# Performance work log

Measured on AMD Instinct MI355X. Metric: run time of the kernel, lower is better.

The kernel has to match this reference:

```python
"""One inference step (prompt + sample groups) of a 4-layer hybrid decoder trunk.

Each layer (sandwich RMSNorm around both sub-layers):
  h = RMSNorm_pre_mix(x)
  z = h @ w_in   (single combined input projection, columns partitioned as
                  [pool a (512) | sgu u (1024) | sgu v (1024) | gate_a (1024) | gate_b (1024)])
  branch A (multi-scale causal pooling, 4 channel groups of 128, windows 2/4/8/16):
      p = per_group_linear(trailing_mean_w(a) - a) * pool_scale ; A = p @ w_branch_a
  branch B (chunked causal spatial gating, 8 head groups of 128 channels, chunks of 128):
      u, v = gelu(.) ; v = LayerNorm(v) ; B = (u * (tril(W_s[h]) v + b_s[h])) @ w_branch_b
  m = sigmoid(gate_a) * A + sigmoid(gate_b) * B
  x = x + RMSNorm_post_mix(m @ w_out)
  x = x + RMSNorm_post_ffn(relu(RMSNorm_pre_ffn(x) @ w_up)^2 @ w_down)

Inputs:
  x_prompt   (BATCH, SEQ, D_MODEL)            positions 0..SEQ-1
  x_sample   (DEC_BATCH, DEC_SEQ, D_MODEL)    positions PAST_LEN..PAST_LEN+DEC_SEQ-1
  state_pool (DEPTH, DEC_BATCH, POOL_BUF, WIDTH_A)  last 15 pooling-input rows per layer
  weights stacked over a leading DEPTH axis.
Outputs (tuple):
  y_prompt          (BATCH, SEQ, D_MODEL)
  y_sample          (DEC_BATCH, DEC_SEQ, D_MODEL)
  state_pool_prompt (DEPTH, BATCH, POOL_BUF, WIDTH_A)      last 15 pooling-input rows left by the prompt
  state_pool_sample (DEPTH, DEC_BATCH, POOL_BUF, WIDTH_A)  updated last 15 pooling-input rows of the sample group
  state_v_sample    (DEPTH, DEC_BATCH, DEC_SEQ, WIDTH_B)    normalised v rows of the new (open) 128-chunk
"""
import jax, jax.numpy as jnp
from jax import lax

D_MODEL = 1024
BATCH = 8
SEQ = 2048
DEPTH = 4
DEC_BATCH = 128
DEC_SEQ = 8
PAST_LEN = 16384

POOL_WINDOWS = (2, 4, 8, 16)
N_POOL_GROUPS = len(POOL_WINDOWS)
POOL_GROUP_DIM = D_MODEL // 8
WIDTH_A = N_POOL_GROUPS * POOL_GROUP_DIM
POOL_BUF = max(POOL_WINDOWS) - 1
CHUNK = 128
N_SGU_HEADS = 8
SGU_HEAD_DIM = D_MODEL // N_SGU_HEADS
WIDTH_B = N_SGU_HEADS * SGU_HEAD_DIM
D_FF = 4 * D_MODEL
D_IN = WIDTH_A + 2 * WIDTH_B + 2 * D_MODEL
EPS = 1e-6


def rmsnorm(x, g):
    xf = x.astype(jnp.float32)
    y = xf * lax.rsqrt(jnp.mean(xf * xf, axis=-1, keepdims=True) + EPS)
    return (y * g.astype(jnp.float32)).astype(x.dtype)


def layernorm(x, g, b):
    xf = x.astype(jnp.float32)
    mu = jnp.mean(xf, axis=-1, keepdims=True)
    xc = xf - mu
    y = xc * lax.rsqrt(jnp.mean(xc * xc, axis=-1, keepdims=True) + EPS)
    return (y * g.astype(jnp.float32) + b.astype(jnp.float32)).astype(x.dtype)


def pool_mixer(a, buf, start_pos, w_pg, pool_scale):
    """a: (B, T, WIDTH_A) pooling input; buf: (B, POOL_BUF, WIDTH_A) previous rows.
    Trailing causal mean over w positions (count = number of valid positions) minus the token."""
    bsz, t_len, _ = a.shape
    ext = jnp.concatenate([buf, a], axis=1)
    cs = jnp.cumsum(ext.astype(jnp.float32), axis=1)
    cs = jnp.pad(cs, ((0, 0), (1, 0), (0, 0)))
    pos = start_pos + jnp.arange(t_len)
    hi = cs[:, POOL_BUF + 1:POOL_BUF + 1 + t_len]
    means = []
    for g, w in enumerate(POOL_WINDOWS):
        sl = slice(g * POOL_GROUP_DIM, (g + 1) * POOL_GROUP_DIM)
        lo = cs[:, POOL_BUF + 1 - w:POOL_BUF + 1 - w + t_len, sl]
        cnt = jnp.minimum(w, pos + 1).astype(jnp.float32)[None, :, None]
        means.append((hi[..., sl] - lo) / cnt)
    d = (jnp.concatenate(means, axis=-1) - a.astype(jnp.float32)).astype(a.dtype)
    d = d.reshape(bsz, t_len, N_POOL_GROUPS, POOL_GROUP_DIM)
    y = jnp.einsum('btgc,gcd->btgd', d, w_pg).reshape(bsz, t_len, WIDTH_A) * pool_scale
    return y, ext[:, -POOL_BUF:]


def spatial_gating(u, v, w_s, b_s, ln_g, ln_b):
    """u, v: (B, T, WIDTH_B); chunks of CHUNK positions starting at a 128-aligned position.
    Returns u * (tril(W_s[h]) LN(v) + b_s[h]) and the normalised v rows."""
    bsz, t_len, _ = v.shape
    v = layernorm(v, ln_g, ln_b)
    n_chunks = -(-t_len // CHUNK)
    pad = n_chunks * CHUNK - t_len
    vp = jnp.pad(v, ((0, 0), (0, pad), (0, 0))).reshape(bsz, n_chunks, CHUNK, N_SGU_HEADS, SGU_HEAD_DIM)
    mask = jnp.tril(jnp.ones((CHUNK, CHUNK), dtype=bool))
    wm = jnp.where(mask[None], w_s, jnp.zeros((), w_s.dtype))
    s = jnp.einsum('hts,bnshd->bnthd', wm, vp) + b_s.T[None, None, :, :, None]
    s = s.reshape(bsz, n_chunks * CHUNK, WIDTH_B)[:, :t_len]
    return u * s, v


def layer(x, buf, start_pos, w_in, w_pg, pool_scale, w_s, b_s, ln_g, ln_b,
          w_ba, w_bb, w_out, w_up, w_down, g_pre_mix, g_post_mix, g_pre_ffn, g_post_ffn):
    h = rmsnorm(x, g_pre_mix)
    z = h @ w_in
    c0 = WIDTH_A
    c1 = c0 + WIDTH_B
    c2 = c1 + WIDTH_B
    c3 = c2 + D_MODEL
    a, u, v, ga, gb = z[..., :c0], z[..., c0:c1], z[..., c1:c2], z[..., c2:c3], z[..., c3:]
    ya, new_buf = pool_mixer(a, buf, start_pos, w_pg, pool_scale)
    yb, v_rows = spatial_gating(jax.nn.gelu(u), jax.nn.gelu(v), w_s, b_s, ln_g, ln_b)
    m = jax.nn.sigmoid(ga) * (ya @ w_ba) + jax.nn.sigmoid(gb) * (yb @ w_bb)
    x = x + rmsnorm(m @ w_out, g_post_mix)
    f = jnp.square(jax.nn.relu(rmsnorm(x, g_pre_ffn) @ w_up)) @ w_down
    x = x + rmsnorm(f, g_post_ffn)
    return x, new_buf, v_rows


def setup_inputs(seed: int = 0) -> dict:
    key = jax.random.key(seed)
    ks = jax.random.split(key, 24)
    f32 = jnp.float32

    def nrm(k, shape, scale):
        return jax.random.normal(k, shape, f32) * scale

    return {
        "x_prompt": nrm(ks[0], (BATCH, SEQ, D_MODEL), 1.0),
        "x_sample": nrm(ks[1], (DEC_BATCH, DEC_SEQ, D_MODEL), 1.0),
        "state_pool": nrm(ks[2], (DEPTH, DEC_BATCH, POOL_BUF, WIDTH_A), 1.0),
        "w_in": nrm(ks[3], (DEPTH, D_MODEL, D_IN), D_MODEL ** -0.5),
        "w_pool_grp": nrm(ks[4], (DEPTH, N_POOL_GROUPS, POOL_GROUP_DIM, POOL_GROUP_DIM), POOL_GROUP_DIM ** -0.5),
        "pool_scale": 1.0 + nrm(ks[5], (DEPTH, WIDTH_A), 0.1),
        "w_spatial": nrm(ks[6], (DEPTH, N_SGU_HEADS, CHUNK, CHUNK), 0.1),
        "b_spatial": 1.0 + nrm(ks[7], (DEPTH, N_SGU_HEADS, CHUNK), 0.1),
        "ln_v_g": 1.0 + nrm(ks[8], (DEPTH, WIDTH_B), 0.05),
        "ln_v_b": nrm(ks[9], (DEPTH, WIDTH_B), 0.02),
        "w_branch_a": nrm(ks[10], (DEPTH, WIDTH_A, D_MODEL), WIDTH_A ** -0.5),
        "w_branch_b": nrm(ks[11], (DEPTH, WIDTH_B, D_MODEL), WIDTH_B ** -0.5),
        "w_out": nrm(ks[12], (DEPTH, D_MODEL, D_MODEL), D_MODEL ** -0.5),
        "w_up": nrm(ks[13], (DEPTH, D_MODEL, D_FF), D_MODEL ** -0.5),
        "w_down": nrm(ks[14], (DEPTH, D_FF, D_MODEL), D_FF ** -0.5),
        "g_pre_mix": 1.0 + nrm(ks[15], (DEPTH, D_MODEL), 0.05),
        "g_post_mix": 1.0 + nrm(ks[16], (DEPTH, D_MODEL), 0.05),
        "g_pre_ffn": 1.0 + nrm(ks[17], (DEPTH, D_MODEL), 0.05),
        "g_post_ffn": 1.0 + nrm(ks[18], (DEPTH, D_MODEL), 0.05),
    }


def reference(x_prompt, x_sample, state_pool, w_in, w_pool_grp, pool_scale, w_spatial, b_spatial,
              ln_v_g, ln_v_b, w_branch_a, w_branch_b, w_out, w_up, w_down,
              g_pre_mix, g_post_mix, g_pre_ffn, g_post_ffn):
    xp = x_prompt
    xs = x_sample
    buf_p0 = jnp.zeros((xp.shape[0], POOL_BUF, WIDTH_A), xp.dtype)
    pool_p, pool_s, v_s = [], [], []
    for l in range(DEPTH):
        params = (w_in[l], w_pool_grp[l], pool_scale[l], w_spatial[l], b_spatial[l], ln_v_g[l], ln_v_b[l],
                  w_branch_a[l], w_branch_b[l], w_out[l], w_up[l], w_down[l],
                  g_pre_mix[l], g_post_mix[l], g_pre_ffn[l], g_post_ffn[l])
        xp, bp, _ = layer(xp, buf_p0, 0, *params)
        xs, bs, vs = layer(xs, state_pool[l], PAST_LEN, *params)
        pool_p.append(bp)
        pool_s.append(bs)
        v_s.append(vs)
    state_pool_prompt = jnp.stack(pool_p)
    state_pool_sample = jnp.stack(pool_s)
    state_v_sample = jnp.stack(v_s)
    return (xp, xs, state_pool_prompt, state_pool_sample, state_v_sample)
```

## Files before the change

kernel.hip:

```cpp
#include <hip/hip_runtime.h>
#include <hip/hip_cooperative_groups.h>
#include <cstdio>
namespace cg = cooperative_groups;

#ifndef MK_NOHOOK
#define MK_NOHOOK 0
#endif
#ifndef MK_SMASK
#define MK_SMASK 511
#endif
#define LAS __attribute__((address_space(3)))
typedef unsigned short bf16_t;
typedef short bf16x8 __attribute__((ext_vector_type(8)));
typedef float f32x4 __attribute__((ext_vector_type(4)));
typedef float f32x2 __attribute__((ext_vector_type(2)));
typedef unsigned u32x4 __attribute__((ext_vector_type(4)));
typedef unsigned u32x2 __attribute__((ext_vector_type(2)));

namespace {
constexpr int MP = 16384, MS = 1024, M = MP + MS;
constexpr int D = 1024, DIN = 4608, DFF = 4096, DEPTH = 4, WA = 512;
constexpr int KAB = 1536;
constexpr float EPS = 1e-6f;
constexpr size_t MiB = 1u << 20;
constexpr size_t WBLK = 31 * MiB;
constexpr size_t WOFF_IN = 0, WOFF_AB = 9 * MiB, WOFF_OUT = 12 * MiB, WOFF_UP = 14 * MiB, WOFF_DN = 22 * MiB, WOFF_SP = 30 * MiB;
constexpr size_t WS_XB = 62 * MiB;
constexpr size_t OUT_MSCR = 34 * MiB;
constexpr size_t WS_BIG = 96 * MiB, BIG_BLK = 2 * MiB;
constexpr size_t SEG_B = 512 * 1024;
constexpr size_t WS_AF = 232 * MiB, AF_BLK = 512 * 1024;
constexpr size_t WS_DY = 266 * MiB, DY_BLK = 768 * 1024;
constexpr size_t WS_RSA = 317 * MiB, WS_RSB = 317 * MiB + 128 * 1024, WS_LNP = 318 * MiB;
constexpr size_t WS_BAR = 321 * MiB, BAR_CNT_OFF = 65536, CTL_BYTES = 1 * MiB, WS_END = 322 * MiB;
enum { C_X = 0, C_G1 = 1, C_MIX = 2, C_G2 = 3, C_G3 = 4, C_R1 = 5, C_G4 = 6, C_G5 = 7, C_G1S = 8 };
constexpr int NPANEL = 68;
constexpr size_t OUT_X = 0, OUT_PP = (size_t)M * D, OUT_PS = OUT_PP + (size_t)DEPTH * 8 * 15 * WA, OUT_VS = OUT_PS + (size_t)DEPTH * 128 * 15 * WA;
constexpr int LDS_BYTES = 147456;

__device__ __forceinline__ unsigned cvt_pk_bf16(float lo, float hi) { unsigned r; asm volatile("v_cvt_pk_bf16_f32 %0, %1, %2" : "=v"(r) : "v"(lo), "v"(hi)); return r; }
template <int OFF> __device__ __forceinline__ void st16_wt(const void* sbase, unsigned voff, u32x4 v) {
    const __amdgpu_buffer_rsrc_t r = __builtin_amdgcn_make_buffer_rsrc((void*)sbase, 0, 0x40000000, 0x00020000); __builtin_amdgcn_raw_buffer_store_b128(v, r, voff + OFF, 0, 16); }
__device__ __forceinline__ void st8b_wt(const void* sbase, unsigned voff, u32x2 v) {
    const __amdgpu_buffer_rsrc_t r = __builtin_amdgcn_make_buffer_rsrc((void*)sbase, 0, 0x40000000, 0x00020000); __builtin_amdgcn_raw_buffer_store_b64(v, r, voff, 0, 16); }
__device__ __forceinline__ void st8_wt(void* p, f32x2 v) { asm volatile("global_store_dwordx2 %0, %1, off sc1" :: "v"(p), "v"(v) : "memory"); }
__device__ __forceinline__ float bf_lo(unsigned w) { return __uint_as_float(w << 16); }
__device__ __forceinline__ float bf_hi(unsigned w) { return __uint_as_float(w & 0xffff0000u); }
__device__ __forceinline__ float sigmoidf_(float x) { return __builtin_amdgcn_rcpf(1.0f + __builtin_amdgcn_exp2f(-1.44269504f * x)); }
__device__ __forceinline__ float gelu_tanh(float x) { const float y = 1.5957691216f * (x + 0.044715f * x * x * x); return x * sigmoidf_(y); }
__device__ __forceinline__ int lane_id() { int x; asm volatile("v_mbcnt_lo_u32_b32 %0, -1, 0\n\tv_mbcnt_hi_u32_b32 %0, -1, %0" : "=v"(x)); return x; }
__device__ __forceinline__ int launder_v(int x) { asm volatile("" : "+v"(x)); return x; }
__device__ __forceinline__ float shfl_xor_l(float v, int o, int lane) { return __int_as_float(__builtin_amdgcn_ds_bpermute(4 * (lane ^ o), __float_as_int(v))); }
__device__ __forceinline__ float wave_sum(float v, int lane) {
#pragma unroll
    for (int o = 1; o < 64; o <<= 1) v += shfl_xor_l(v, o, lane);
    return v;
}

// ... 41 lines not shown
        if (nloc == 0u) { xcd_barrier_complete(bar, b.x, nloc, nx); b.st[0] = nloc; b.st[1] = nx; }
        const unsigned old = xb_add(&bar[XB_XSUB(b.x)], 1u);
        const unsigned gen = old / nloc;
        if (old + 1u == (gen + 1u) * nloc) {
            __builtin_amdgcn_fence(__ATOMIC_RELEASE, "agent");
            asm volatile("s_waitcnt vmcnt(0)" ::: "memory");
            const unsigned og = xb_add(&bar[XB_TOP], 1u);
            const unsigned tg = og / nx;
            if (og + 1u == (tg + 1u) * nx) xb_add(&bar[XB_TOPGEN], 1u);
            else XB_SPIN(xb_ld(&bar[XB_TOPGEN]) == tg, bar);
            __builtin_amdgcn_fence(__ATOMIC_ACQUIRE, "agent");
            xb_add(&bar[XB_XGEN(b.x)], 1u);
            asm volatile("s_waitcnt vmcnt(0)" ::: "memory");
        } else {
            XB_SPIN(xb_ld(&bar[XB_XGEN(b.x)]) == gen, bar);
            __builtin_amdgcn_fence(__ATOMIC_ACQUIRE, "agent");
            asm volatile("s_waitcnt vmcnt(0)" ::: "memory");
        }
    }
    __syncthreads();
}

struct Dep { unsigned* cl; unsigned* tmo; const unsigned* prevmix; const unsigned* prep; unsigned nprep; };
__device__ __forceinline__ unsigned* cnt_ptr(unsigned char* ws, int l, int stage) { return (unsigned*)(ws + WS_BAR + BAR_CNT_OFF) + (size_t)((l * 9 + stage) * NPANEL) * 64; }
__device__ __forceinline__ void dep_wait1(const unsigned* w, unsigned need, unsigned* tmo, int tid) {
    unsigned polls = 0;
    while ((unsigned)__builtin_amdgcn_readfirstlane(__hip_atomic_load(w, __ATOMIC_RELAXED, __HIP_MEMORY_SCOPE_AGENT)) < need) {
        if ((++polls & 255u) == 0u) { if (__builtin_amdgcn_readfirstlane(__hip_atomic_load(tmo, __ATOMIC_RELAXED, __HIP_MEMORY_SCOPE_AGENT)) != 0u) break;
            if (polls > (1u << 17)) { if (tid == 0) __hip_atomic_store(tmo, 1u, __ATOMIC_RELAXED, __HIP_MEMORY_SCOPE_AGENT); break; } }
        __builtin_amdgcn_s_sleep(2); }
}
__device__ __forceinline__ void dep_wait(const unsigned* w, unsigned need, unsigned* tmo, int tid) {
    if (tid < 64) { dep_wait1(w, need, tmo, tid); __builtin_amdgcn_fence(__ATOMIC_ACQUIRE, "agent"); asm volatile("s_waitcnt vmcnt(0)" ::: "memory"); }
    asm volatile("" ::: "memory"); __builtin_amdgcn_s_barrier(); asm volatile("" ::: "memory");
}
__device__ __forceinline__ void dep_wait2(const unsigned* w0, const unsigned* w1, unsigned need, unsigned* tmo, int tid) {
    if (tid < 64) { dep_wait1(w0, need, tmo, tid); dep_wait1(w1, need, tmo, tid); __builtin_amdgcn_fence(__ATOMIC_ACQUIRE, "agent"); asm volatile("s_waitcnt vmcnt(0)" ::: "memory"); }
    asm volatile("" ::: "memory"); __builtin_amdgcn_s_barrier(); asm volatile("" ::: "memory");
}
template <class Sel>
__device__ __forceinline__ void dep_wait_many(const unsigned* cbase, int n, unsigned need, unsigned* tmo, int tid, const Sel& sel) {
    if (tid < 64) { unsigned polls = 0;
        for (;;) { const unsigned a = tid < n ? __hip_atomic_load(cbase + 64 * sel(tid), __ATOMIC_RELAXED, __HIP_MEMORY_SCOPE_AGENT) : need;
            const unsigned b = tid + 64 < n ? __hip_atomic_load(cbase + 64 * sel(tid + 64), __ATOMIC_RELAXED, __HIP_MEMORY_SCOPE_AGENT) : need;
            if (__all(a >= need && b >= need)) break;
            if ((++polls & 255u) == 0u) { if (__builtin_amdgcn_readfirstlane(__hip_atomic_load(tmo, __ATOMIC_RELAXED, __HIP_MEMORY_SCOPE_AGENT)) != 0u) break;
                if (polls > (1u << 17)) { if (tid == 0) __hip_atomic_store(tmo, 1u, __ATOMIC_RELAXED, __HIP_MEMORY_SCOPE_AGENT); break; } }
// ... 12 lines not shown
__device__ __forceinline__ void dep_done(unsigned* c, int tid) {
    asm volatile("s_waitcnt vmcnt(0)" ::: "memory"); __builtin_amdgcn_s_barrier(); asm volatile("" ::: "memory");
    if (tid == 0) { __builtin_amdgcn_fence(__ATOMIC_RELEASE, "agent"); asm volatile("s_waitcnt vmcnt(0)" ::: "memory"); __hip_atomic_fetch_add(c, 1u, __ATOMIC_RELAXED, __HIP_MEMORY_SCOPE_AGENT); }
}

constexpr int BM = 256, BK = 64, HALF = 128, HTB = HALF * BK * 2, NXCD = 8, WGM = 8;
__device__ __forceinline__ int lds_byte(int r, int c) { const int st = (r >> 4) * 2 + (c >> 5), rr = r & 15, cc = c & 31, ob = rr * 64 + cc * 2; return st * 1024 + (ob ^ (((ob >> 9) & 1) << 5)); }
__device__ __forceinline__ void stage_rc(int b, int& R, int& C) { const int st = b / 1024, sb = b % 1024, swz = sb ^ (((sb >> 9) & 1) << 5); R = (st >> 1) * 16 + swz / 64; C = (st & 1) * 32 + (swz % 64) / 2; }
__device__ __forceinline__ int perm32(int rho) { const int n = rho >> 4, i = rho & 15; return 8 * (i >> 2) + 4 * n + (i & 3); }

struct Unit { int pm, pn, sub; };
__device__ __forceinline__ bool tile_of(long L, int nM, int nN, int& pm, int& pn) {
    const int nwg = nM * nN; if (L >= nwg) return false;
    int wgid = (int)L; { const int q = nwg / NXCD, r = nwg % NXCD, xcd = wgid % NXCD, off = wgid / NXCD; wgid = (xcd < r ? xcd * (q + 1) : r * (q + 1) + (xcd - r) * q) + off; }
    const int nig = WGM * nN, gid = wgid / nig, fm = gid * WGM, gsz = (nM - fm) < WGM ? (nM - fm) : WGM;
    pm = fm + ((wgid % nig) % gsz); pn = (wgid % nig) / gsz; return true;
}
template <int MODE, int SCHED>
__device__ __forceinline__ bool get_unit(int i, int G, int c, int nM, int nN, int NT, Unit& u, int& kofs, int& nt) {
    const int round = MODE == 1 ? (i >> 1) : i;
    if (MODE == 1) { u.sub = i & 1; kofs = u.sub * 512; nt = u.sub ? 16 : 8; } else { u.sub = 0; kofs = 0; nt = NT; }
    if (SCHED == 0 || G != 256) return tile_of((long)round * G + c, nM, nN, u.pm, u.pn);
    const int v = (c & 7) * 32 + (c >> 3), h = v >> 4, p = v - h - 1; const bool heavy = (v & 15) == 0;
    if (SCHED == 6) {
        const int x = v >> 5, w32 = v & 31, pos = round * 32 + w32; if (pos >= 153) return false;
        if (pos < 9) { const int e = x * 9 + pos; u.pm = 64 + e / 18; u.pn = e % 18; } else { const int i = pos - 9; u.pn = i >> 3; u.pm = 8 * x + (i & 7); }
        return true;
    }
    if (SCHED == 1) {
        if (heavy) return false;
        const int x = p / 30, q = p - 30 * x, tl = round * 30 + q; if (tl >= 136) return false;
        u.pm = tl >> 1; u.pn = 2 * x + (tl & 1); return true;
    } else if (SCHED == 2) {
        int j;
        if (heavy) { if (round >= 2) return false; j = h * 2 + round; }
        else { if (round >= 1) return false; const int x = p / 30, q = p - 30 * x; j = (q >= 16) ? 32 + x * 14 + (q - 16) : 144 + x * 16 + q; }
        u.pm = j >> 2; u.pn = j & 3; return true;
    } else if (SCHED == 3) {
        int j;
        if (heavy) { if (round >= 2) return false; j = 240 + round * 16 + h; } else { if (round >= 1) return false; j = p; }
        u.pm = j >> 2; u.pn = j & 3; return true;
    } else {
        if (heavy) return false;
        int j;
        if (round == 0) j = p; else if (round == 1 && p < 32) j = 240 + p; else return false;
        u.pm = j >> 2; u.pn = j & 3; return true;
    }
}

template <int MODE, int SCHED, int WST, int NEED, int DST, class Epi>
__device__ __forceinline__ void gemm_phase(const int wid_, LAS unsigned char* lds, const bf16_t* Ab, const size_t tstepA, const bf16_t* Bb, const int ld, const int nM, const int nN, const Epi& E, const Dep& dep) {
// ... 14 lines not shown
        __builtin_amdgcn_global_load_lds((const unsigned*)((const char*)(gbase) + (voff)[_i]), (LAS unsigned*)(lds + (bufoff) + ldsw + _i * 8192), 16, 0, 0); } while (0)
#define PG8_LDA(dst, b, h) do { _Pragma("unroll") for (int m = 0; m < 4; ++m) _Pragma("unroll") for (int k = 0; k < 2; ++k) dst[m][k] = *(const LAS bf16x8*)(lds + PG8_SA(b, h) + aoff + m * 2048 + k * 1024); } while (0)
#define PG8_LDB(dst, b, h) do { _Pragma("unroll") for (int n = 0; n < 2; ++n) _Pragma("unroll") for (int k = 0; k < 2; ++k) dst[n][k] = *(const LAS bf16x8*)(lds + PG8_SB(b, h) + boff + n * 2048 + k * 1024); } while (0)
#define PG8_MMA(ai, bj, At, Bt) do { __builtin_amdgcn_s_setprio(1); _Pragma("unroll") for (int m = 0; m < 4; ++m) _Pragma("unroll") for (int n = 0; n < 2; ++n) _Pragma("unroll") for (int k = 0; k < 2; ++k) \
        acc[ai][bj][m][n] = __builtin_amdgcn_mfma_f32_16x16x32_bf16(Bt[n][k], At[m][k], acc[ai][bj][m][n], 0, 0, 0); __builtin_amdgcn_s_setprio(0); } while (0)
#define PG8_WAIT_V(n) asm volatile("s_waitcnt vmcnt(" #n ")" ::: "memory")
#define PG8_WAIT_L(n) asm volatile("s_waitcnt lgkmcnt(" #n ")" ::: "memory")
#define PG8_BAR __builtin_amdgcn_s_barrier()
#define PG8_SCHED __builtin_amdgcn_sched_barrier(0)
    Unit cur, nxt; int ui = 0, kofs, nt, nkofs = 0, nnt = 0, pend = -1;
    if (!get_unit<MODE, SCHED>(0, G, c, nM, nN, NT, cur, kofs, nt)) return;
    f32x4 acc[2][2][4][2];
#pragma unroll
    for (int a = 0; a < 2; ++a)
#pragma unroll
        for (int b = 0; b < 2; ++b)
#pragma unroll
            for (int m = 0; m < 4; ++m)
#pragma unroll
                for (int n = 0; n < 2; ++n) acc[a][b][m][n] = (f32x4){0.f, 0.f, 0.f, 0.f};
    bf16x8 At[4][2], B0[2][2], B1[2][2];
    const char* cA = (const char*)Ab + (size_t)cur.pm * tstepA + (size_t)kofs * 2; const char* cB = (const char*)Bb + (size_t)cur.pn * tstepB + (size_t)kofs * 2;
    if (NEED > 0) { if (WST == C_X) { const int q = cur.pm + 1 < NPANEL ? cur.pm + 1 : cur.pm; dep_wait3(dep.cl + (WST * NPANEL + cur.pm) * 64, (unsigned)NEED, dep.prevmix + 64 * q, dep.prevmix == dep.prep ? 0u : 24u, dep.prep, dep.nprep, dep.tmo, tid); }
                    else if (WST == C_MIX) dep_wait3(dep.cl + (WST * NPANEL + cur.pm) * 64, (unsigned)NEED, dep.cl + (C_G1S * NPANEL + cur.pm) * 64, 64u, dep.cl + (C_G1S * NPANEL + cur.pm) * 64, 64u, dep.tmo, tid);
                    else dep_wait(dep.cl + (WST * NPANEL + cur.pm) * 64, (unsigned)NEED, dep.tmo, tid); }
    PG8_STAGE(PG8_SB(0, 0), cB, voffB); PG8_STAGE(PG8_SB(0, 1), cB + hstep, voffB); PG8_STAGE(PG8_SA(0, 0), cA, voffA); PG8_STAGE(PG8_SA(0, 1), cA + hstep, voffA);
    if (wr == 1) PG8_BAR;
    PG8_WAIT_V(2); PG8_BAR;
    PG8_STAGE(PG8_SB(1, 0), cB + kstep, voffB); PG8_STAGE(PG8_SA(1, 0), cA + kstep, voffA); PG8_STAGE(PG8_SB(1, 1), cB + hstep + kstep, voffB);
    PG8_WAIT_V(6); PG8_BAR;
    for (;;) {
        const bool has_next = get_unit<MODE, SCHED>(ui + 1, G, c, nM, nN, NT, nxt, nkofs, nnt);
        const char* nA = has_next ? (const char*)Ab + (size_t)nxt.pm * tstepA + (size_t)nkofs * 2 : cA; const char* nB = has_next ? (const char*)Bb + (size_t)nxt.pn * tstepB + (size_t)nkofs * 2 : cB;
        const int ntc = MODE == 0 ? NT : nt;
        for (int t = 0; t < ntc; t += 2) {
            const bool last = (t == ntc - 2);
            const char* a1 = cA + (size_t)(t + 1) * kstep;
            const char* a2 = last ? nA : cA + (size_t)(t + 2) * kstep; const char* b2 = last ? nB : cB + (size_t)(t + 2) * kstep;
            const char* a3 = a2 + kstep; const char* b3 = b2 + kstep;
#if !MK_NOHOOK
            if (NEED > 0 && last && has_next && (MODE == 0 || nxt.sub == 0)) { if (WST == C_X) { const int q = nxt.pm + 1 < NPANEL ? nxt.pm + 1 : nxt.pm; dep_wait3(dep.cl + (WST * NPANEL + nxt.pm) * 64, (unsigned)NEED, dep.prevmix + 64 * q, dep.prevmix == dep.prep ? 0u : 24u, dep.prep, dep.nprep, dep.tmo, tid); }
                else if (WST == C_MIX) dep_wait3(dep.cl + (WST * NPANEL + nxt.pm) * 64, (unsigned)NEED, dep.cl + (C_G1S * NPANEL + nxt.pm) * 64, 64u, dep.cl + (C_G1S * NPANEL + nxt.pm) * 64, 64u, dep.tmo, tid);
                else dep_wait(dep.cl + (WST * NPANEL + nxt.pm) * 64, (unsigned)NEED, dep.tmo, tid); }
#endif
            PG8_LDB(B0, 0, 0); PG8_LDB(B1, 0, 1); PG8_SCHED; PG8_LDA(At, 0, 0); PG8_STAGE(PG8_SA(1, 1), a1 + hstep, voffA);
            PG8_WAIT_V(8); PG8_WAIT_L(0); PG8_BAR; PG8_MMA(0, 0, At, B0); PG8_MMA(0, 1, At, B1); PG8_BAR; PG8_SCHED;
            PG8_LDA(At, 0, 1); PG8_STAGE(PG8_SB(0, 0), b2, voffB); PG8_STAGE(PG8_SB(0, 1), b2 + hstep, voffB); PG8_STAGE(PG8_SA(0, 0), a2, voffA);
            PG8_WAIT_V(8); PG8_WAIT_L(0); PG8_BAR; PG8_MMA(1, 0, At, B0); PG8_MMA(1, 1, At, B1); PG8_BAR; PG8_SCHED;
            PG8_LDB(B0, 1, 0); PG8_LDB(B1, 1, 1); PG8_SCHED; PG8_LDA(At, 1, 0); PG8_STAGE(PG8_SA(0, 1), a2 + hstep, voffA);
            PG8_WAIT_V(8); PG8_WAIT_L(0); PG8_BAR; PG8_MMA(0, 0, At, B0); PG8_MMA(0, 1, At, B1); PG8_BAR; PG8_SCHED;
            PG8_LDA(At, 1, 1); PG8_STAGE(PG8_SB(1, 0), b3, voffB); PG8_STAGE(PG8_SB(1, 1), b3 + hstep, voffB); PG8_STAGE(PG8_SA(1, 0), a3, voffA);
            PG8_WAIT_V(8); PG8_WAIT_L(0); PG8_BAR; PG8_MMA(1, 0, At, B0); PG8_MMA(1, 1, At, B1); PG8_BAR; PG8_SCHED;
        }
        if (wr == 0) PG8_BAR;
        if (DST >= 0 && pend >= 0) { PG8_WAIT_V(0); if (lane_id() == 0) __hip_atomic_fetch_add(dep.cl + (DST * NPANEL + pend) * 64, 1u, __ATOMIC_RELAXED, __HIP_MEMORY_SCOPE_AGENT); pend = -1; }
        E(acc, cur, wr, wc, lane);
        if (DST >= 0 && (MODE == 0 || cur.sub == 1)) {
            if (SCHED == 1 && ui == 0) { PG8_WAIT_V(0); if (lane_id() == 0) __hip_atomic_fetch_add(dep.cl + (DST * NPANEL + cur.pm) * 64, 1u, __ATOMIC_RELAXED, __HIP_MEMORY_SCOPE_AGENT); }
            else pend = cur.pm + ((DST == C_G1 && cur.pn >= 10) ? (C_G1S - C_G1) * NPANEL : 0); }
        if (!has_next) break;
        if (MODE == 0 || cur.sub == 1)
#pragma unroll
        for (int a = 0; a < 2; ++a)
#pragma unroll
            for (int b = 0; b < 2; ++b)
#pragma unroll
                for (int m = 0; m < 4; ++m)
#pragma unroll
                    for (int n = 0; n < 2; ++n) acc[a][b][m][n] = (f32x4){0.f, 0.f, 0.f, 0.f};
        cur = nxt; cA = nA; cB = nB; nt = nnt; ++ui;
        if (wr == 1) PG8_BAR;
    }
    PG8_WAIT_V(0);
    if (DST >= 0 && pend >= 0 && lane_id() == 0) __hip_atomic_fetch_add(dep.cl + (DST * NPANEL + pend) * 64, 1u, __ATOMIC_RELAXED, __HIP_MEMORY_SCOPE_AGENT);
    PG8_BAR;
#undef PG8_SA
#undef PG8_SB
#undef PG8_STAGE
#undef PG8_LDA
#undef PG8_LDB
#undef PG8_MMA
#undef PG8_WAIT_V
// ... 176 lines not shown
        if (r < I_FOLD) {
            const int g = r >> 9, cb = (r >> 4) & 31, nb = r & 15, n = nb * 64 + lane;
            float acc[4] = {0.f, 0.f, 0.f, 0.f};
            const float* pg = w_pg + ((size_t)g * 128 + cb * 4) * 128;
            for (int d0 = 0; d0 < 128; d0 += 16) { float wv[16];
#pragma unroll
                for (int q = 0; q < 16; ++q) wv[q] = w_ba[(size_t)(g * 128 + d0 + q) * D + n];
#pragma unroll
                for (int q = 0; q < 16; ++q) { const float x = wv[q] * pscale[g * 128 + d0 + q];
#pragma unroll
                    for (int j = 0; j < 4; ++j) acc[j] += pg[j * 128 + d0 + q] * x; } }
            u32x2 o; o.x = cvt_pk_bf16(acc[0], acc[1]); o.y = cvt_pk_bf16(acc[2], acc[3]);
            st8b_wt(wb + WOFF_AB, (unsigned)(n * KAB + g * 128 + cb * 4) * 2u, o); continue; } r -= I_FOLD;
        {
            const int e0 = r * 512 + lane * 8, s0 = e0 & 127, t = (e0 >> 7) & 127;
            const f32x4 x0 = *(const f32x4*)(w_sp + e0), x1 = *(const f32x4*)(w_sp + e0 + 4); float v[8] = {x0[0], x0[1], x0[2], x0[3], x1[0], x1[1], x1[2], x1[3]};
#pragma unroll
            for (int j = 0; j < 8; ++j) v[j] = (s0 + j <= t) ? v[j] : 0.f;
            u32x4 o; o.x = cvt_pk_bf16(v[0], v[1]); o.y = cvt_pk_bf16(v[2], v[3]); o.z = cvt_pk_bf16(v[4], v[5]); o.w = cvt_pk_bf16(v[6], v[7]);
            st16_wt<0>(wb + WOFF_SP, (unsigned)e0 * 2u, o); }
    }
}

__device__ __forceinline__ void phase_r0(Ptrs& P, int tid, int wave, int lane) {
    bf16_t* xb = (bf16_t*)(P.ws + WS_XB); float* rsa = (float*)(P.ws + WS_RSA);
    for (int it = blockIdx.x; it < NPANEL * 8; it += gridDim.x) {
        for (int i = 0; i < 4; ++i) { const int m = it * 32 + wave * 4 + i;
            const float* src = m < MP ? P.in[0] + (size_t)m * D : P.in[1] + (size_t)(m - MP) * D;
            f32x4 v[4]; float ss = 0.f;
#pragma unroll
            for (int j = 0; j < 4; ++j) { v[j] = *(const f32x4*)(src + 256 * j + 4 * lane); ss += (v[j][0] * v[j][0] + v[j][1] * v[j][1]) + (v[j][2] * v[j][2] + v[j][3] * v[j][3]); }
            ss = wave_sum(ss, lane);
#pragma unroll
            for (int j = 0; j < 4; ++j) { u32x2 w; w.x = cvt_pk_bf16(v[j][0], v[j][1]); w.y = cvt_pk_bf16(v[j][2], v[j][3]); st8b_wt(xb, (unsigned)(m * D + 256 * j + 4 * lane) * 2u, w); }
            if (lane == 0) __hip_atomic_store((unsigned*)(rsa + m), __float_as_uint(1.0f / sqrtf(ss * (1.0f / D) + EPS)), __ATOMIC_RELAXED, __HIP_MEMORY_SCOPE_AGENT); }
        dep_done_wt(cnt_ptr(P.ws, 0, C_X) + 64 * (it >> 3), tid, 2u);
    }
}
__device__ __forceinline__ void phase_res(Ptrs& P, const float* g, float* rs_out, const unsigned char* fptr, const size_t fblk, const unsigned* cwait, unsigned* cdone, unsigned* tmo, const bool final_out, int tid, int wave, int lane) {
    float* yo = P.out + OUT_X; bf16_t* xb = (bf16_t*)(P.ws + WS_XB);
    f32x4 gv[4];
#pragma unroll
    for (int j = 0; j < 4; ++j) gv[j] = *(const f32x4*)(g + 256 * j + 4 * lane);
    for (int it = blockIdx.x; it < NPANEL * 8; it += gridDim.x) {
        const int pm = it >> 3;
        dep_wait(cwait + 64 * pm, 32u, tmo, tid);
        const bf16_t* fb = (const bf16_t*)(fptr + (size_t)pm * fblk);
        for (int i = 0; i < 4; ++i) { const int lr = (it & 7) * 32 + wave * 4 + i, m = pm * BM + lr;
            f32x4 fv[4], xv[4]; float ss = 0.f;
#pragma unroll
            for (int j = 0; j < 4; ++j) { const u32x2 fw = *(const u32x2*)(fb + (size_t)lr * D + 256 * j + 4 * lane); fv[j] = (f32x4){bf_lo(fw.x), bf_hi(fw.x), bf_lo(fw.y), bf_hi(fw.y)};
                const u32x2 xw = *(const u32x2*)(xb + (size_t)m * D + 256 * j + 4 * lane); xv[j] = (f32x4){bf_lo(xw.x), bf_hi(xw.x), bf_lo(xw.y), bf_hi(xw.y)};
                ss += (fv[j][0] * fv[j][0] + fv[j][1] * fv[j][1]) + (fv[j][2] * fv[j][2] + fv[j][3] * fv[j][3]); }
            const float c = 1.0f / sqrtf(wave_sum(ss, lane) * (1.0f / D) + EPS); float s2 = 0.f;
#pragma unroll
            for (int j = 0; j < 4; ++j) { xv[j] = xv[j] + fv[j] * c * gv[j]; s2 += (xv[j][0] * xv[j][0] + xv[j][1] * xv[j][1]) + (xv[j][2] * xv[j][2] + xv[j][3] * xv[j][3]); }
            if (final_out) {
#pragma unroll
                for (int j = 0; j < 4; ++j) *(f32x4*)(yo + (size_t)m * D + 256 * j + 4 * lane) = xv[j];
            } else {
                s2 = wave_sum(s2, lane);
#pragma unroll
                for (int j = 0; j < 4; ++j) { u32x2 w; w.x = cvt_pk_bf16(xv[j][0], xv[j][1]); w.y = cvt_pk_bf16(xv[j][2], xv[j][3]); st8b_wt(xb, (unsigned)(m * D + 256 * j + 4 * lane) * 2u, w); }
                if (lane == 0) __hip_atomic_store((unsigned*)(rs_out + m), __float_as_uint(1.0f / sqrtf(s2 * (1.0f / D) + EPS)), __ATOMIC_RELAXED, __HIP_MEMORY_SCOPE_AGENT); } }
        if (cdone) dep_done_wt(cdone + 64 * pm, tid, 2u);
    }
}

constexpr int VT_LD = 136;
__device__ __forceinline__ void sgu_item(Ptrs& P, int l, int item, LAS unsigned char* lds, int tid, int wave, int lane) {
    const int chunk = item >> 3, h = item & 7, row0 = chunk * 128, pm = chunk >> 1, lr0 = (chunk & 1) * 128; const bool is_sample = chunk >= 128;
    const int fr = lane & 15, fq = lane >> 4;
    LAS float* st = (LAS float*)lds;
    LAS bf16_t* VT = (LAS bf16_t*)(lds + 1024);
    const float* lnpart = (const float*)(P.ws + WS_LNP);
    const bf16_t* ub = (const bf16_t*)(P.ws + WS_BIG + (size_t)pm * BIG_BLK) + (size_t)lr0 * D; const bf16_t* gvb = ub + SEG_B / 2;
    const bf16_t* wsp = (const bf16_t*)(P.ws + (size_t)(l & 1) * WBLK + WOFF_SP);
    bf16_t* dyb = (bf16_t*)(P.ws + WS_DY + (size_t)pm * DY_BLK) + (size_t)lr0 * KAB;
    const float* lng = P.in[8] + (size_t)l * D; const float* lnb = P.in[9] + (size_t)l * D; const float* bsp = P.in[7] + (size_t)l * 8 * 128;
    const int w = wave, k1 = w >> 1, k0 = is_sample ? k1 : 0;
    bf16x8 af[4];
#pragma unroll
    for (int k = 0; k < 4; ++k) { af[k] = (bf16x8){0, 0, 0, 0, 0, 0, 0, 0};
        if (!is_sample) { if (k <= k1) af[k] = *(const bf16x8*)(wsp + ((size_t)(h * 128 + 16 * w + fr)) * 128 + 32 * k + 8 * fq); }
        else if (k == k1 && fq == 2 * (w & 1) + (fr >> 3)) af[k] = *(const bf16x8*)(wsp + ((size_t)(h * 128 + (fr & 7))) * 128); }
    const int tl = 16 * w + fr; const float bias = bsp[h * 128 + (is_sample ? (fr & 7) : tl)];
    u32x2 uu[8];
#pragma unroll
// ... 66 lines not shown
        const int seq = (chunk - 128) * 16 + rs; const float* sp = P.in[2] + ((size_t)l * 128 + seq) * 15 * WA + ch; const int gr0 = MP + seq * 8;
        bf16_t* dyb = (bf16_t*)(P.ws + WS_DY + (size_t)(chunk >> 1) * DY_BLK) + (size_t)((chunk & 1) * 128) * KAB;
        float* po = P.out + OUT_PS + ((size_t)l * 128 + seq) * 15 * WA + ch;
#pragma unroll
        for (int k = 0; k < W + 7; ++k) { const int e = 15 - (W - 1) + k; rows[k] = e < 15 ? *(const f32x4*)(sp + (size_t)e * WA) : ld_a(ws, gr0 + e - 15, ch); }
#pragma unroll
        for (int i = 0; i < 7; ++i) *(f32x4*)(po + (size_t)i * WA) = *(const f32x4*)(sp + (size_t)(8 + i) * WA);
        f32x4 S = (f32x4){0.f, 0.f, 0.f, 0.f};
#pragma unroll
        for (int k = 0; k < W - 1; ++k) S = S + rows[k];
#pragma unroll
        for (int i = 0; i < 8; ++i) { const f32x4 cur = rows[W - 1 + i];
            S = S + cur; const f32x4 d = S * (1.0f / (float)W) - cur;
            u32x2 o; o.x = cvt_pk_bf16(d[0], d[1]); o.y = cvt_pk_bf16(d[2], d[3]); st8b_wt(dyb, (unsigned)((rs * 8 + i) * KAB + ch) * 2u, o);
            *(f32x4*)(po + (size_t)(7 + i) * WA) = cur;
            S = S - rows[i]; }
    }
}
__device__ __forceinline__ void pool_item(Ptrs& P, int l, int item, int tid) {
    const int chunk = item >> 2, g = item & 3;
    if (g == 0) pool_w<2>(P, l, chunk, g, tid); else if (g == 1) pool_w<4>(P, l, chunk, g, tid); else if (g == 2) pool_w<8>(P, l, chunk, g, tid); else pool_w<16>(P, l, chunk, g, tid);
}
__device__ __forceinline__ void phase_mix(Ptrs& P, int l, LAS unsigned char* lds, unsigned* tmo, int tid, int wave, int lane) {
    const unsigned* cw = cnt_ptr(P.ws, l, C_G1);
    for (int it = blockIdx.x; it < NPANEL * 12; it += gridDim.x) {
        const int pm = it / 12, r = it - pm * 12;
        if (r < 8) { const int chunk = pm * 2 + (r >> 2), h0 = (r & 3) * 2;
            dep_wait(cw + 64 * pm, 80u, tmo, tid);
            sgu_item(P, l, chunk * 8 + h0, lds, tid, wave, lane); __syncthreads(); sgu_item(P, l, chunk * 8 + h0 + 1, lds, tid, wave, lane);
        } else { const int chunk = pm * 2 + ((r - 8) >> 1), g0 = ((r - 8) & 1) * 2;
            if ((chunk & 1) == 0 && chunk < 128 && (chunk & 15) != 0) dep_wait2(cw + 64 * pm, cw + 64 * (pm - 1), 80u, tmo, tid); else dep_wait(cw + 64 * pm, 80u, tmo, tid);
            pool_item(P, l, chunk * 4 + g0, tid); pool_item(P, l, chunk * 4 + g0 + 1, tid); }
        dep_done_wt(cnt_ptr(P.ws, l, C_MIX) + 64 * pm, tid, 2u);
        __syncthreads();
    }
}
}

__global__ void __launch_bounds__(512, 2) mk_fwd(Params prm) {
    extern __shared__ __attribute__((aligned(16))) unsigned char lds_raw[];
    LAS unsigned char* lds = (LAS unsigned char*)lds_raw;
    cg::grid_group grid = cg::this_grid();
    volatile LAS unsigned* bst = (volatile LAS unsigned*)(lds + 131072 + 512);
    if (threadIdx.x < 2) bst[threadIdx.x] = 0u;
    __syncthreads();
    (void)xcd_barrier_post((unsigned*)(prm.ws + WS_BAR), bst);
    if (prm.ph_hi < 0) grid.sync();
    constexpr int nM = M / BM;
    const int wave = __builtin_amdgcn_readfirstlane(threadIdx.x >> 6);
    constexpr size_t TS1K = (size_t)BM * D * 2;
    {
        const int lane = launder_v(lane_id()), tid = wave * 64 + lane;
        Ptrs& P = *kargs();
        phase_r0(P, tid, wave, lane); prep_layer(P, 0, lds, wave, lane, blockIdx.x, gridDim.x);
        xcd_barrier((unsigned*)(P.ws + WS_BAR), (volatile LAS unsigned*)(lds + 131072 + 512), tid);
    }
    for (int l = 0; l < DEPTH; ++l) {
        for (int s = 0; s < 9; ++s) {
            const int lane = launder_v(lane_id()), tid = wave * 64 + lane;
            Ptrs& P = *kargs(); unsigned char* ws = P.ws; unsigned char* wb = ws + (size_t)(l & 1) * WBLK;
            unsigned* tmo = (unsigned*)(ws + WS_BAR) + XB_TMO;
            const unsigned* prepc = cnt_ptr(ws, 5, 0) + 64 * l;
            Dep dp{cnt_ptr(ws, l, 0), tmo, l >= 1 ? cnt_ptr(ws, l - 1, C_MIX) : prepc, prepc, l >= 1 ? (gridDim.x == 256 ? 208u : gridDim.x) : 0u};
            if (s == 0 && ((MK_SMASK >> 0) & 1)) {
                EpiIn E{ws};
                gemm_phase<0, 6, C_X, 16, C_G1, EpiIn>(wave, lds, (const bf16_t*)(ws + WS_XB), TS1K, (const bf16_t*)(wb + WOFF_IN), D, nM, DIN / BM, E, dp);
            } else if (s == 2 && ((MK_SMASK >> 2) & 1)) {
                phase_mix(P, l, lds, tmo, tid, wave, lane);
            } else if (s == 3 && ((MK_SMASK >> 3) & 1)) {
                EpiAB E{ws, (unsigned char*)P.out + OUT_MSCR};
                gemm_phase<1, 3, C_MIX, 24, C_G2, EpiAB>(wave, lds, (const bf16_t*)(ws + WS_DY), DY_BLK, (const bf16_t*)(wb + WOFF_AB), KAB, nM, D / BM, E, dp);
            } else if (s == 4 && ((MK_SMASK >> 4) & 1)) {
                EpiF E{(unsigned char*)P.out, AF_BLK};
                gemm_phase<0, 4, C_G2, 32, C_G3, EpiF>(wave, lds, (const bf16_t*)((unsigned char*)P.out + OUT_MSCR), TS1K, (const bf16_t*)(wb + WOFF_OUT), D, nM, D / BM, E, dp);
                if (l + 1 < DEPTH) {
                    const int c = blockIdx.x, v = (c & 7) * 32 + (c >> 3), h = v >> 4, p = v - h - 1; const bool sub = gridDim.x == 256;
                    if (!sub || ((v & 15) != 0 && p >= 32)) {
                        if (l >= 1) dep_wait_many(cnt_ptr(ws, l - 1, C_G5), NPANEL, 32u, tmo, tid, [](int i) { return i; });
                        if (sub) prep_layer(P, l + 1, lds, wave, lane, p - 32, 208); else prep_layer(P, l + 1, lds, wave, lane, blockIdx.x, gridDim.x);
                        dep_done_wt(cnt_ptr(ws, 5, 0) + 64 * (l + 1), tid); }
                }
            } else if (s == 5 && ((MK_SMASK >> 5) & 1)) {
                phase_res(P, P.in[16] + (size_t)l * D, (float*)(ws + WS_RSB), (const unsigned char*)P.out, AF_BLK, cnt_ptr(ws, l, C_G3), cnt_ptr(ws, l, C_R1), tmo, false, tid, wave, lane);
                if (l + 1 == DEPTH) xcd_barrier((unsigned*)(ws + WS_BAR), (volatile LAS unsigned*)(lds + 131072 + 512), tid);
            } else if (s == 6 && ((MK_SMASK >> 6) & 1)) {
                EpiUp E{ws};
                gemm_phase<0, 1, C_R1, 16, C_G4, EpiUp>(wave, lds, (const bf16_t*)(ws + WS_XB), TS1K, (const bf16_t*)(wb + WOFF_UP), D, nM, DFF / BM, E, dp);
            } else if (s == 7 && ((MK_SMASK >> 7) & 1)) {
                EpiF E{ws + WS_DY, DY_BLK};
                gemm_phase<0, 2, C_G4, 128, C_G5, EpiF>(wave, lds, (const bf16_t*)(ws + WS_BIG), BIG_BLK, (const bf16_t*)(wb + WOFF_DN), DFF, nM, D / BM, E, dp);
            } else if (s == 8 && ((MK_SMASK >> 8) & 1)) {
                phase_res(P, P.in[18] + (size_t)l * D, (float*)(ws + WS_RSA), ws + WS_DY, DY_BLK, cnt_ptr(ws, l, C_G5), l + 1 < DEPTH ? cnt_ptr(ws, l + 1, C_X) : nullptr, tmo, l + 1 == DEPTH, tid, wave, lane);
            }
            __syncthreads();
        }
    }
}

extern "C" void kernel_launch(void* const* d_in, const int* in_sizes, int n_in, void* d_out, int out_size, void* d_ws, size_t ws_size, hipStream_t stream) {
    static int grid = 0;
    if (grid == 0) {
        if (n_in != 19 || in_sizes[0] != MP * D || in_sizes[1] != MS * D || ws_size < WS_END || (size_t)out_size != OUT_VS + (size_t)DEPTH * MS * D) {
            fprintf(stderr, "kernel_launch: unexpected shapes / workspace (n_in %d, ws %zu, out %d); nothing launched\n", n_in, ws_size, out_size); grid = -1; return; }
        int dev = 0, cus = 0, per_cu = 0;
        if (hipGetDevice(&dev) != hipSuccess || hipDeviceGetAttribute(&cus, hipDeviceAttributeMultiprocessorCount, dev) != hipSuccess) { grid = -1; return; }
        if (hipFuncSetAttribute((const void*)mk_fwd, hipFuncAttributeMaxDynamicSharedMemorySize, LDS_BYTES) != hipSuccess) { fprintf(stderr, "kernel_launch: hipFuncSetAttribute failed\n"); grid = -1; return; }
        if (hipOccupancyMaxActiveBlocksPerMultiprocessor(&per_cu, (const void*)mk_fwd, 512, LDS_BYTES) != hipSuccess || per_cu < 1) { fprintf(stderr, "kernel_launch: occupancy query says %d\n", per_cu); per_cu = 1; }
        (void)hipGetLastError();
        grid = cus * 1;
    }
    if (grid < 0) return;
    if (hipMemsetAsync((char*)d_ws + WS_BAR, 0, CTL_BYTES, stream) != hipSuccess) { fprintf(stderr, "kernel_launch: memset failed\n"); return; }
    Params a{};
    for (int i = 0; i < 19; ++i) a.in[i] = (const float*)d_in[i];
    a.out = (float*)d_out; a.ws = (unsigned char*)d_ws;
// ... 6 lines not shown
```

Measured before the change: 2.684 ms.

## Use atomic ticket work-claiming for mix and residual phases, drop split G1 counter

The mix and residual-norm phases stop using a static blockIdx-strided loop. Each block now claims its next item from a global atomic ticket, broadcast through LDS, so blocks that finish early pick up more work. The custom SCHED 6 tile order and the separate G1S counter for the upper G1 columns are removed. The input GEMM goes back to the default tile schedule, and mix items now wait for the full G1 panel count (144) instead of the split 80/64 counts. This trades finer dependency tracking and a tuned tile order for dynamic load balancing, at the cost of an extra atomic and two barriers per item.

```diff
diff --git a/kernel.hip b/kernel.hip
--- a/kernel.hip
+++ b/kernel.hip
@@ -33,7 +33,7 @@
 constexpr size_t WS_DY = 266 * MiB, DY_BLK = 768 * 1024;
 constexpr size_t WS_RSA = 317 * MiB, WS_RSB = 317 * MiB + 128 * 1024, WS_LNP = 318 * MiB;
 constexpr size_t WS_BAR = 321 * MiB, BAR_CNT_OFF = 65536, CTL_BYTES = 1 * MiB, WS_END = 322 * MiB;
-enum { C_X = 0, C_G1 = 1, C_MIX = 2, C_G2 = 3, C_G3 = 4, C_R1 = 5, C_G4 = 6, C_G5 = 7, C_G1S = 8 };
+enum { C_X = 0, C_G1 = 1, C_MIX = 2, C_G2 = 3, C_G3 = 4, C_R1 = 5, C_G4 = 6, C_G5 = 7 };
 constexpr int NPANEL = 68;
 constexpr size_t OUT_X = 0, OUT_PP = (size_t)M * D, OUT_PS = OUT_PP + (size_t)DEPTH * 8 * 15 * WA, OUT_VS = OUT_PS + (size_t)DEPTH * 128 * 15 * WA;
 constexpr int LDS_BYTES = 147456;
@@ -121,7 +121,7 @@
 }
 
 struct Dep { unsigned* cl; unsigned* tmo; const unsigned* prevmix; const unsigned* prep; unsigned nprep; };
-__device__ __forceinline__ unsigned* cnt_ptr(unsigned char* ws, int l, int stage) { return (unsigned*)(ws + WS_BAR + BAR_CNT_OFF) + (size_t)((l * 9 + stage) * NPANEL) * 64; }
+__device__ __forceinline__ unsigned* cnt_ptr(unsigned char* ws, int l, int stage) { return (unsigned*)(ws + WS_BAR + BAR_CNT_OFF) + (size_t)((l * 8 + stage) * NPANEL) * 64; }
 __device__ __forceinline__ void dep_wait1(const unsigned* w, unsigned need, unsigned* tmo, int tid) {
     unsigned polls = 0;
     while ((unsigned)__builtin_amdgcn_readfirstlane(__hip_atomic_load(w, __ATOMIC_RELAXED, __HIP_MEMORY_SCOPE_AGENT)) < need) {
@@ -180,11 +180,6 @@
     if (MODE == 1) { u.sub = i & 1; kofs = u.sub * 512; nt = u.sub ? 16 : 8; } else { u.sub = 0; kofs = 0; nt = NT; }
     if (SCHED == 0 || G != 256) return tile_of((long)round * G + c, nM, nN, u.pm, u.pn);
     const int v = (c & 7) * 32 + (c >> 3), h = v >> 4, p = v - h - 1; const bool heavy = (v & 15) == 0;
-    if (SCHED == 6) {
-        const int x = v >> 5, w32 = v & 31, pos = round * 32 + w32; if (pos >= 153) return false;
-        if (pos < 9) { const int e = x * 9 + pos; u.pm = 64 + e / 18; u.pn = e % 18; } else { const int i = pos - 9; u.pn = i >> 3; u.pm = 8 * x + (i & 7); }
-        return true;
-    }
     if (SCHED == 1) {
         if (heavy) return false;
         const int x = p / 30, q = p - 30 * x, tl = round * 30 + q; if (tl >= 136) return false;
@@ -245,7 +240,6 @@
     bf16x8 At[4][2], B0[2][2], B1[2][2];
     const char* cA = (const char*)Ab + (size_t)cur.pm * tstepA + (size_t)kofs * 2; const char* cB = (const char*)Bb + (size_t)cur.pn * tstepB + (size_t)kofs * 2;
     if (NEED > 0) { if (WST == C_X) { const int q = cur.pm + 1 < NPANEL ? cur.pm + 1 : cur.pm; dep_wait3(dep.cl + (WST * NPANEL + cur.pm) * 64, (unsigned)NEED, dep.prevmix + 64 * q, dep.prevmix == dep.prep ? 0u : 24u, dep.prep, dep.nprep, dep.tmo, tid); }
-                    else if (WST == C_MIX) dep_wait3(dep.cl + (WST * NPANEL + cur.pm) * 64, (unsigned)NEED, dep.cl + (C_G1S * NPANEL + cur.pm) * 64, 64u, dep.cl + (C_G1S * NPANEL + cur.pm) * 64, 64u, dep.tmo, tid);
                     else dep_wait(dep.cl + (WST * NPANEL + cur.pm) * 64, (unsigned)NEED, dep.tmo, tid); }
     PG8_STAGE(PG8_SB(0, 0), cB, voffB); PG8_STAGE(PG8_SB(0, 1), cB + hstep, voffB); PG8_STAGE(PG8_SA(0, 0), cA, voffA); PG8_STAGE(PG8_SA(0, 1), cA + hstep, voffA);
     if (wr == 1) PG8_BAR;
@@ -263,7 +257,6 @@
             const char* a3 = a2 + kstep; const char* b3 = b2 + kstep;
 #if !MK_NOHOOK
             if (NEED > 0 && last && has_next && (MODE == 0 || nxt.sub == 0)) { if (WST == C_X) { const int q = nxt.pm + 1 < NPANEL ? nxt.pm + 1 : nxt.pm; dep_wait3(dep.cl + (WST * NPANEL + nxt.pm) * 64, (unsigned)NEED, dep.prevmix + 64 * q, dep.prevmix == dep.prep ? 0u : 24u, dep.prep, dep.nprep, dep.tmo, tid); }
-                else if (WST == C_MIX) dep_wait3(dep.cl + (WST * NPANEL + nxt.pm) * 64, (unsigned)NEED, dep.cl + (C_G1S * NPANEL + nxt.pm) * 64, 64u, dep.cl + (C_G1S * NPANEL + nxt.pm) * 64, 64u, dep.tmo, tid);
                 else dep_wait(dep.cl + (WST * NPANEL + nxt.pm) * 64, (unsigned)NEED, dep.tmo, tid); }
 #endif
             PG8_LDB(B0, 0, 0); PG8_LDB(B1, 0, 1); PG8_SCHED; PG8_LDA(At, 0, 0); PG8_STAGE(PG8_SA(1, 1), a1 + hstep, voffA);
@@ -280,7 +273,7 @@
         E(acc, cur, wr, wc, lane);
         if (DST >= 0 && (MODE == 0 || cur.sub == 1)) {
             if (SCHED == 1 && ui == 0) { PG8_WAIT_V(0); if (lane_id() == 0) __hip_atomic_fetch_add(dep.cl + (DST * NPANEL + cur.pm) * 64, 1u, __ATOMIC_RELAXED, __HIP_MEMORY_SCOPE_AGENT); }
-            else pend = cur.pm + ((DST == C_G1 && cur.pn >= 10) ? (C_G1S - C_G1) * NPANEL : 0); }
+            else pend = cur.pm; }
         if (!has_next) break;
         if (MODE == 0 || cur.sub == 1)
 #pragma unroll
@@ -503,6 +496,9 @@
     }
 }
 
+__device__ __forceinline__ unsigned* ticket_ptr(unsigned char* ws, int l, int k) { return cnt_ptr(ws, 5, 0) + 64 * (8 + l * 3 + k); }
+__device__ __forceinline__ int claim_bcast(unsigned v, volatile LAS unsigned* slot, int tid) { if (tid == 0) slot[0] = v; __syncthreads(); const int r = (int)slot[0]; __syncthreads(); return r; }
+
 __device__ __forceinline__ void phase_r0(Ptrs& P, int tid, int wave, int lane) {
     bf16_t* xb = (bf16_t*)(P.ws + WS_XB); float* rsa = (float*)(P.ws + WS_RSA);
     for (int it = blockIdx.x; it < NPANEL * 8; it += gridDim.x) {
@@ -518,12 +514,15 @@
         dep_done_wt(cnt_ptr(P.ws, 0, C_X) + 64 * (it >> 3), tid, 2u);
     }
 }
-__device__ __forceinline__ void phase_res(Ptrs& P, const float* g, float* rs_out, const unsigned char* fptr, const size_t fblk, const unsigned* cwait, unsigned* cdone, unsigned* tmo, const bool final_out, int tid, int wave, int lane) {
+__device__ __forceinline__ void phase_res(Ptrs& P, const float* g, float* rs_out, const unsigned char* fptr, const size_t fblk, const unsigned* cwait, unsigned* cdone, unsigned* tmo, const bool final_out, unsigned* ticket, LAS unsigned char* lds, int tid, int wave, int lane) {
     float* yo = P.out + OUT_X; bf16_t* xb = (bf16_t*)(P.ws + WS_XB);
     f32x4 gv[4];
 #pragma unroll
     for (int j = 0; j < 4; ++j) gv[j] = *(const f32x4*)(g + 256 * j + 4 * lane);
-    for (int it = blockIdx.x; it < NPANEL * 8; it += gridDim.x) {
+    volatile LAS unsigned* slot = (volatile LAS unsigned*)(lds + 131072 + 1024);
+    int it = claim_bcast(tid == 0 ? __hip_atomic_fetch_add(ticket, 1u, __ATOMIC_RELAXED, __HIP_MEMORY_SCOPE_AGENT) : 0u, slot, tid);
+    while (it < NPANEL * 8) {
+        unsigned nx = 0u; if (tid == 0) nx = __hip_atomic_fetch_add(ticket, 1u, __ATOMIC_RELAXED, __HIP_MEMORY_SCOPE_AGENT);
         const int pm = it >> 3;
         dep_wait(cwait + 64 * pm, 32u, tmo, tid);
         const bf16_t* fb = (const bf16_t*)(fptr + (size_t)pm * fblk);
@@ -545,6 +544,7 @@
                 for (int j = 0; j < 4; ++j) { u32x2 w; w.x = cvt_pk_bf16(xv[j][0], xv[j][1]); w.y = cvt_pk_bf16(xv[j][2], xv[j][3]); st8b_wt(xb, (unsigned)(m * D + 256 * j + 4 * lane) * 2u, w); }
                 if (lane == 0) __hip_atomic_store((unsigned*)(rs_out + m), __float_as_uint(1.0f / sqrtf(s2 * (1.0f / D) + EPS)), __ATOMIC_RELAXED, __HIP_MEMORY_SCOPE_AGENT); } }
         if (cdone) dep_done_wt(cdone + 64 * pm, tid, 2u);
+        it = claim_bcast(nx, slot, tid);
     }
 }
 
@@ -657,17 +657,20 @@
     if (g == 0) pool_w<2>(P, l, chunk, g, tid); else if (g == 1) pool_w<4>(P, l, chunk, g, tid); else if (g == 2) pool_w<8>(P, l, chunk, g, tid); else pool_w<16>(P, l, chunk, g, tid);
 }
 __device__ __forceinline__ void phase_mix(Ptrs& P, int l, LAS unsigned char* lds, unsigned* tmo, int tid, int wave, int lane) {
-    const unsigned* cw = cnt_ptr(P.ws, l, C_G1);
-    for (int it = blockIdx.x; it < NPANEL * 12; it += gridDim.x) {
+    const unsigned* cw = cnt_ptr(P.ws, l, C_G1); unsigned* ticket = ticket_ptr(P.ws, l, 0);
+    volatile LAS unsigned* slot = (volatile LAS unsigned*)(lds + 131072 + 1024);
+    int it = claim_bcast(tid == 0 ? __hip_atomic_fetch_add(ticket, 1u, __ATOMIC_RELAXED, __HIP_MEMORY_SCOPE_AGENT) : 0u, slot, tid);
+    while (it < NPANEL * 12) {
+        unsigned nx = 0u; if (tid == 0) nx = __hip_atomic_fetch_add(ticket, 1u, __ATOMIC_RELAXED, __HIP_MEMORY_SCOPE_AGENT);
         const int pm = it / 12, r = it - pm * 12;
         if (r < 8) { const int chunk = pm * 2 + (r >> 2), h0 = (r & 3) * 2;
-            dep_wait(cw + 64 * pm, 80u, tmo, tid);
+            dep_wait(cw + 64 * pm, 144u, tmo, tid);
             sgu_item(P, l, chunk * 8 + h0, lds, tid, wave, lane); __syncthreads(); sgu_item(P, l, chunk * 8 + h0 + 1, lds, tid, wave, lane);
         } else { const int chunk = pm * 2 + ((r - 8) >> 1), g0 = ((r - 8) & 1) * 2;
-            if ((chunk & 1) == 0 && chunk < 128 && (chunk & 15) != 0) dep_wait2(cw + 64 * pm, cw + 64 * (pm - 1), 80u, tmo, tid); else dep_wait(cw + 64 * pm, 80u, tmo, tid);
+            if ((chunk & 1) == 0 && chunk < 128 && (chunk & 15) != 0) dep_wait2(cw + 64 * pm, cw + 64 * (pm - 1), 144u, tmo, tid); else dep_wait(cw + 64 * pm, 144u, tmo, tid);
             pool_item(P, l, chunk * 4 + g0, tid); pool_item(P, l, chunk * 4 + g0 + 1, tid); }
         dep_done_wt(cnt_ptr(P.ws, l, C_MIX) + 64 * pm, tid, 2u);
-        __syncthreads();
+        it = claim_bcast(nx, slot, tid);
     }
 }
 }
@@ -699,7 +702,7 @@
             Dep dp{cnt_ptr(ws, l, 0), tmo, l >= 1 ? cnt_ptr(ws, l - 1, C_MIX) : prepc, prepc, l >= 1 ? (gridDim.x == 256 ? 208u : gridDim.x) : 0u};
             if (s == 0 && ((MK_SMASK >> 0) & 1)) {
                 EpiIn E{ws};
-                gemm_phase<0, 6, C_X, 16, C_G1, EpiIn>(wave, lds, (const bf16_t*)(ws + WS_XB), TS1K, (const bf16_t*)(wb + WOFF_IN), D, nM, DIN / BM, E, dp);
+                gemm_phase<0, 0, C_X, 16, C_G1, EpiIn>(wave, lds, (const bf16_t*)(ws + WS_XB), TS1K, (const bf16_t*)(wb + WOFF_IN), D, nM, DIN / BM, E, dp);
             } else if (s == 2 && ((MK_SMASK >> 2) & 1)) {
                 phase_mix(P, l, lds, tmo, tid, wave, lane);
             } else if (s == 3 && ((MK_SMASK >> 3) & 1)) {
@@ -716,7 +719,7 @@
                         dep_done_wt(cnt_ptr(ws, 5, 0) + 64 * (l + 1), tid); }
                 }
             } else if (s == 5 && ((MK_SMASK >> 5) & 1)) {
-                phase_res(P, P.in[16] + (size_t)l * D, (float*)(ws + WS_RSB), (const unsigned char*)P.out, AF_BLK, cnt_ptr(ws, l, C_G3), cnt_ptr(ws, l, C_R1), tmo, false, tid, wave, lane);
+                phase_res(P, P.in[16] + (size_t)l * D, (float*)(ws + WS_RSB), (const unsigned char*)P.out, AF_BLK, cnt_ptr(ws, l, C_G3), cnt_ptr(ws, l, C_R1), tmo, false, ticket_ptr(ws, l, 1), lds, tid, wave, lane);
                 if (l + 1 == DEPTH) xcd_barrier((unsigned*)(ws + WS_BAR), (volatile LAS unsigned*)(lds + 131072 + 512), tid);
             } else if (s == 6 && ((MK_SMASK >> 6) & 1)) {
                 EpiUp E{ws};
@@ -725,7 +728,7 @@
                 EpiF E{ws + WS_DY, DY_BLK};
                 gemm_phase<0, 2, C_G4, 128, C_G5, EpiF>(wave, lds, (const bf16_t*)(ws + WS_BIG), BIG_BLK, (const bf16_t*)(wb + WOFF_DN), DFF, nM, D / BM, E, dp);
             } else if (s == 8 && ((MK_SMASK >> 8) & 1)) {
-                phase_res(P, P.in[18] + (size_t)l * D, (float*)(ws + WS_RSA), ws + WS_DY, DY_BLK, cnt_ptr(ws, l, C_G5), l + 1 < DEPTH ? cnt_ptr(ws, l + 1, C_X) : nullptr, tmo, l + 1 == DEPTH, tid, wave, lane);
+                phase_res(P, P.in[18] + (size_t)l * D, (float*)(ws + WS_RSA), ws + WS_DY, DY_BLK, cnt_ptr(ws, l, C_G5), l + 1 < DEPTH ? cnt_ptr(ws, l + 1, C_X) : nullptr, tmo, l + 1 == DEPTH, ticket_ptr(ws, l, 2), lds, tid, wave, lane);
             }
             __syncthreads();
         }
```

Result: faster. 2.608 ms (-2.8%).
